# Optimization experiments

Measured on AMD Instinct MI355X. Metric: run time of the kernel, lower is better.

## Reference

```python
import jax, jax.numpy as jnp
from jax import lax

D_MODEL = 1024
BATCH = 8
SEQ = 4096
DEPTH = 1
DEC_BATCH = 16
DEC_SEQ = 16

N_MEM = 256
N_XHEADS = 4
XHEAD_DIM = D_MODEL // N_XHEADS
D_CONV = 512
CONV_WIDTH = 31
CONV_BUF = CONV_WIDTH - 1
D_RWKV = 1024
RWKV_HEAD = 64
RWKV_HEADS = D_RWKV // RWKV_HEAD
D_DECAY_LORA = 64
D_AAA_LORA = 64
D_GATE_LORA = 128
N_BRANCH = 2
D_FF = -(-8 * D_MODEL // (3 * 256)) * 256
EPS_RMS = 1e-6
EPS_LN = 1e-5
EPS_GN = RWKV_HEAD * 1e-5
D_SHIFT = 3 * D_RWKV + D_DECAY_LORA + D_AAA_LORA + D_GATE_LORA
OFF_RWKV = 2 * D_CONV
OFF_GATE = OFF_RWKV + D_SHIFT
D_IN = OFF_GATE + N_BRANCH * D_MODEL


def _rms(x, g):
    xf = x.astype(jnp.float32)
    y = xf * lax.rsqrt(jnp.mean(xf * xf, -1, keepdims=True) + EPS_RMS) * g.astype(jnp.float32)
    return y.astype(x.dtype)


def _layernorm(x, g, b):
    xf = x.astype(jnp.float32)
    mu = jnp.mean(xf, -1, keepdims=True)
    var = jnp.mean(jnp.square(xf - mu), -1, keepdims=True)
    return ((xf - mu) * lax.rsqrt(var + EPS_LN) * g.astype(jnp.float32) + b.astype(jnp.float32)).astype(x.dtype)


def _wkv7(r, w, k, v, kk, a, s0):
    def step(S, inp):
        r_t, w_t, k_t, v_t, kk_t, a_t = inp
        sa = jnp.einsum('bhvk,bhk->bhv', S, -kk_t)
        S = (S * w_t[:, :, None, :] + sa[..., None] * (kk_t * a_t)[:, :, None, :]
             + v_t[..., None] * k_t[:, :, None, :])
        return S, jnp.einsum('bhvk,bhk->bhv', S, r_t)
    xs = tuple(jnp.moveaxis(t, 1, 0) for t in (r, w, k, v, kk, a))
    s_fin, ys = lax.scan(step, s0, xs)
    return jnp.moveaxis(ys, 0, 1), s_fin


def _mixer(xn, conv_buf, shift_buf, wkv_state, p):
    f32 = jnp.float32
    B, T, _ = xn.shape
    proj = xn @ p["w_in"]
    conv_in = proj[..., :OFF_RWKV]
    pr = proj[..., OFF_RWKV:OFF_GATE]
    gates = jax.nn.sigmoid(proj[..., OFF_GATE:])

    u = conv_in[..., :D_CONV] * jax.nn.sigmoid(conv_in[..., D_CONV:])
    u_pad = jnp.concatenate([conv_buf.astype(u.dtype), u], 1)
    c = lax.conv_general_dilated(u_pad, p["w_dw"][:, None, :], (1,), 'VALID',
                                 dimension_numbers=('NWC', 'WIO', 'NWC'),
                                 feature_group_count=D_CONV) + p["b_dw"]
    c = _layernorm(c, p["ln_conv_g"], p["ln_conv_b"])
    conv_out = jax.nn.silu(c) @ p["w_o_conv"]
    new_conv = u_pad[:, -CONV_BUF:]

    pr_prev = jnp.concatenate([shift_buf.astype(pr.dtype), pr[:, :-1]], 1)
    pm = pr + (pr_prev - pr) * p["mu_shift"]
    new_shift = pr[:, -1:]
    o1 = D_RWKV; o2 = 2 * D_RWKV; o3 = 3 * D_RWKV
    o4 = o3 + D_DECAY_LORA; o5 = o4 + D_AAA_LORA
    r, k, v, wd, ad, gd = jnp.split(pm, [o1, o2, o3, o4, o5], -1)
    w_log = -jax.nn.softplus(-(p["w0"] + jnp.tanh(wd) @ p["w_up"]).astype(f32)) - 0.5
    decay = jnp.exp(-jnp.exp(w_log))
    a = jax.nn.sigmoid((p["a0"] + ad @ p["a_up"]).astype(f32))
    g = jax.nn.sigmoid(gd) @ p["g_up"]
    hs = (B, T, RWKV_HEADS, RWKV_HEAD)
    kf = k.astype(f32)
    kk = (kf * p["k_k"].astype(f32)).reshape(hs)
    kk = kk / jnp.maximum(jnp.sqrt(jnp.sum(kk * kk, -1, keepdims=True)), 1e-12)
    kf = kf * (1.0 + (a - 1.0) * p["k_a"].astype(f32))
    rh = r.astype(f32).reshape(hs)
    kh = kf.reshape(hs)
    vh = v.astype(f32).reshape(hs)
    y, new_wkv = _wkv7(rh, decay.reshape(hs), kh, vh, kk, a.reshape(hs), wkv_state.astype(f32))
    mu = jnp.mean(y, -1, keepdims=True)
    var = jnp.mean(jnp.square(y - mu), -1, keepdims=True)
    y = ((y - mu) * lax.rsqrt(var + EPS_GN)).reshape(B, T, D_RWKV)
    y = y * p["ln_x_g"].astype(f32) + p["ln_x_b"].astype(f32)
    bonus = jnp.sum(rh * kh * p["r_k"].astype(f32), -1, keepdims=True) * vh
    y = y + bonus.reshape(B, T, D_RWKV)
    rwkv_out = (y.astype(xn.dtype) * g) @ p["w_o_rwkv"]

    merged = gates[..., :D_MODEL] * conv_out + gates[..., D_MODEL:] * rwkv_out
    return merged @ p["w_out"], new_conv, new_shift, new_wkv.astype(xn.dtype)


def _mem_kv(mem, g_mem, w_k_mem, w_v_mem):
    B = mem.shape[0]
    mn = _rms(mem, g_mem)
    mk = (mn @ w_k_mem).reshape(B, N_MEM, N_XHEADS, XHEAD_DIM)
    mv = (mn @ w_v_mem).reshape(B, N_MEM, N_XHEADS, XHEAD_DIM)
    return mk, mv


def _cross_attn(xn, mem_k, mem_v, w_q_x, w_o_x):
    B, T, _ = xn.shape
    q = (xn @ w_q_x).reshape(B, T, N_XHEADS, XHEAD_DIM)
    s = jnp.einsum('bthd,bmhd->bhtm', q, mem_k.astype(q.dtype)).astype(jnp.float32) * (XHEAD_DIM ** -0.5)
    pw = jax.nn.softmax(s, -1).astype(xn.dtype)
    o = jnp.einsum('bhtm,bmhd->bthd', pw, mem_v.astype(xn.dtype)).reshape(B, T, D_MODEL)
    return o @ w_o_x


def _swiglu(xn, w_gate, w_up, w_down):
    return (jax.nn.silu(xn @ w_gate) * (xn @ w_up)) @ w_down


def _layer(x, mem_k, mem_v, conv_buf, shift_buf, wkv_state, p):
    mix, new_conv, new_shift, new_wkv = _mixer(_rms(x, p["g_norm_mix"]), conv_buf, shift_buf, wkv_state, p)
    h = x + mix
    h = h + _cross_attn(_rms(h, p["g_norm_x"]), mem_k, mem_v, p["w_q_x"], p["w_o_x"])
    h = h + _swiglu(_rms(h, p["g_norm_ffn"]), p["w_ffn_gate"], p["w_ffn_up"], p["w_ffn_down"])
    return h, new_conv, new_shift, new_wkv


def setup_inputs(seed: int = 0) -> dict:
    key = jax.random.key(seed)
    ks = iter(jax.random.split(key, 64))
    f32 = jnp.float32
    L = DEPTH
    D = D_MODEL

    def nrm(shape, scale):
        return jax.random.normal(next(ks), shape, f32) * scale

    def gain(shape):
        return 1.0 + nrm(shape, 0.02)

    def unif(shape, lo, hi):
        return jax.random.uniform(next(ks), shape, f32, lo, hi)

    return {
        "x_prompt": nrm((BATCH, SEQ, D), 1.0),
        "x_sample": nrm((DEC_BATCH, DEC_SEQ, D), 1.0),
        "cache_mem_k": nrm((L, DEC_BATCH, N_MEM, N_XHEADS, XHEAD_DIM), 1.0),
        "cache_mem_v": nrm((L, DEC_BATCH, N_MEM, N_XHEADS, XHEAD_DIM), 1.0),
        "state_conv": nrm((L, DEC_BATCH, CONV_BUF, D_CONV), 0.5),
        "state_shift": nrm((L, DEC_BATCH, 1, D_SHIFT), 1.0),
        "state_wkv": nrm((L, DEC_BATCH, RWKV_HEADS, RWKV_HEAD, RWKV_HEAD), 1.0),
        "mem_prompt": nrm((BATCH, N_MEM, D), 1.0),
        "g_norm_mix": gain((L, D)),
        "w_in": nrm((L, D, D_IN), D ** -0.5),
        "mu_shift": unif((L, D_SHIFT), 0.0, 1.0),
        "w_dw": nrm((L, CONV_WIDTH, D_CONV), CONV_WIDTH ** -0.5),
        "b_dw": nrm((L, D_CONV), 0.02),
        "ln_conv_g": gain((L, D_CONV)),
        "ln_conv_b": nrm((L, D_CONV), 0.02),
        "w_o_conv": nrm((L, D_CONV, D), D_CONV ** -0.5),
        "w0": unif((L, D_RWKV), -3.0, 1.0),
        "w_up": nrm((L, D_DECAY_LORA, D_RWKV), 0.5 * D_DECAY_LORA ** -0.5),
        "a0": nrm((L, D_RWKV), 0.1),
        "a_up": nrm((L, D_AAA_LORA, D_RWKV), 0.5 * D_AAA_LORA ** -0.5),
        "g_up": nrm((L, D_GATE_LORA, D_RWKV), D_GATE_LORA ** -0.5),
        "k_k": 0.85 + nrm((L, D_RWKV), 0.02),
        "k_a": gain((L, D_RWKV)),
        "r_k": nrm((L, RWKV_HEADS, RWKV_HEAD), 0.1),
        "ln_x_g": gain((L, D_RWKV)),
        "ln_x_b": nrm((L, D_RWKV), 0.02),
        "w_o_rwkv": nrm((L, D_RWKV, D), D_RWKV ** -0.5),
        "w_out": nrm((L, D, D), D ** -0.5),
        "g_norm_x": gain((L, D)),
        "g_mem": gain((L, D)),
        "w_q_x": nrm((L, D, D), D ** -0.5),
        "w_k_mem": nrm((L, D, D), D ** -0.5),
        "w_v_mem": nrm((L, D, D), D ** -0.5),
        "w_o_x": nrm((L, D, D), D ** -0.5),
        "g_norm_ffn": gain((L, D)),
        "w_ffn_gate": nrm((L, D, D_FF), D ** -0.5),
        "w_ffn_up": nrm((L, D, D_FF), D ** -0.5),
        "w_ffn_down": nrm((L, D_FF, D), D_FF ** -0.5),
        "g_norm_final": gain((D,)),
    }


def reference(x_prompt, x_sample, cache_mem_k, cache_mem_v, state_conv, state_shift, state_wkv, mem_prompt,
              g_norm_mix, w_in, mu_shift, w_dw, b_dw, ln_conv_g, ln_conv_b, w_o_conv,
              w0, w_up, a0, a_up, g_up, k_k, k_a, r_k, ln_x_g, ln_x_b, w_o_rwkv, w_out,
              g_norm_x, g_mem, w_q_x, w_k_mem, w_v_mem, w_o_x,
              g_norm_ffn, w_ffn_gate, w_ffn_up, w_ffn_down, g_norm_final):
    Bp = x_prompt.shape[0]
    dt = x_prompt.dtype
    hp, hs = x_prompt, x_sample
    mk_l, mv_l, cp_l, sp_l, wp_l, cs_l, ss_l, ws_l = [], [], [], [], [], [], [], []
    for i in range(DEPTH):
        p = {
            "g_norm_mix": g_norm_mix[i], "w_in": w_in[i], "mu_shift": mu_shift[i],
            "w_dw": w_dw[i], "b_dw": b_dw[i], "ln_conv_g": ln_conv_g[i], "ln_conv_b": ln_conv_b[i],
            "w_o_conv": w_o_conv[i], "w0": w0[i], "w_up": w_up[i], "a0": a0[i], "a_up": a_up[i],
            "g_up": g_up[i], "k_k": k_k[i], "k_a": k_a[i], "r_k": r_k[i], "ln_x_g": ln_x_g[i],
            "ln_x_b": ln_x_b[i], "w_o_rwkv": w_o_rwkv[i], "w_out": w_out[i],
            "g_norm_x": g_norm_x[i], "w_q_x": w_q_x[i], "w_o_x": w_o_x[i],
            "g_norm_ffn": g_norm_ffn[i], "w_ffn_gate": w_ffn_gate[i], "w_ffn_up": w_ffn_up[i],
            "w_ffn_down": w_ffn_down[i],
        }
        mk, mv = _mem_kv(mem_prompt, g_mem[i], w_k_mem[i], w_v_mem[i])
        conv0 = jnp.zeros((Bp, CONV_BUF, D_CONV), dt)
        shift0 = jnp.zeros((Bp, 1, D_SHIFT), dt)
        wkv0 = jnp.zeros((Bp, RWKV_HEADS, RWKV_HEAD, RWKV_HEAD), jnp.float32)
        hp, cp, sp, wp = _layer(hp, mk, mv, conv0, shift0, wkv0, p)
        hs, cs, ss, ws = _layer(hs, cache_mem_k[i], cache_mem_v[i], state_conv[i], state_shift[i],
                                state_wkv[i], p)
        mk_l.append(mk); mv_l.append(mv); cp_l.append(cp); sp_l.append(sp); wp_l.append(wp)
        cs_l.append(cs); ss_l.append(ss); ws_l.append(ws)
    y_prompt = _rms(hp, g_norm_final)
    y_sample = _rms(hs, g_norm_final)
    mem_k_prompt = jnp.stack(mk_l)
    mem_v_prompt = jnp.stack(mv_l)
    conv_prompt = jnp.stack(cp_l)
    shift_prompt = jnp.stack(sp_l)
    wkv_prompt = jnp.stack(wp_l)
    conv_sample = jnp.stack(cs_l)
    shift_sample = jnp.stack(ss_l)
    wkv_sample = jnp.stack(ws_l)
    return (y_prompt, y_sample, mem_k_prompt, mem_v_prompt, conv_prompt, shift_prompt, wkv_prompt,
            conv_sample, shift_sample, wkv_sample)
```

## Files before the change

kernel.hip:

```cpp
#include <hip/hip_runtime.h>
#include <hip/hip_cooperative_groups.h>
#include <cstdio>
namespace cg = cooperative_groups;

#define LAS __attribute__((address_space(3)))
typedef unsigned short bf16_t;
typedef short bf16x8 __attribute__((ext_vector_type(8)));
typedef float f32x4 __attribute__((ext_vector_type(4)));
typedef unsigned u32x4 __attribute__((ext_vector_type(4)));
typedef unsigned u32x2 __attribute__((ext_vector_type(2)));
typedef float f32x2 __attribute__((ext_vector_type(2)));

constexpr int D = 1024, MP = 32768, MS = 256, M = MP + MS, MPAD = M + 256;
constexpr int DSH = 3328, DCV = 512, DFF = 2816;
constexpr int VTLD = 24 * 256;
constexpr int LDS_ST = 132608, LDS_BYTES = LDS_ST + 64;
constexpr int NPHASE = 16;

constexpr size_t O_MK = (size_t)M * D, O_MV = O_MK + 2048 * 1024, O_CP = O_MV + 2048 * 1024, O_SP = O_CP + 8 * 30 * 512,
                 O_WP = O_SP + 8 * 3328, O_CS = O_WP + 8 * 16 * 4096, O_SS = O_CS + 16 * 30 * 512, O_WS = O_SS + 16 * 3328;

enum { I_XP = 0, I_XS, I_CK, I_CV, I_SCONV, I_SSHIFT, I_SWKV, I_MEM, I_GMIX, I_WIN, I_MU, I_WDW, I_BDW, I_LCG, I_LCB, I_WOC, I_W0, I_WUP, I_A0, I_AUP,
       I_GUP, I_KK, I_KA, I_RK, I_LXG, I_LXB, I_WOR, I_WOUT, I_GX, I_GMEM, I_WQ, I_WK, I_WV, I_WOX, I_GFFN, I_WFG, I_WFU, I_WFD, I_GFIN, N_IN };

// ... 317 lines not shown
        FOR_ROWS { ROWDEF rsv[ai][m] = p.ss2[row]; }
        FOR_ROWS { ROWDEF
            const float rs = rsqrtf(rsv[ai][m] * (1.f / 1024.f) + 1e-6f);
            const f32x4 g0 = acc[ai][0][m][0] * rs, g1 = acc[ai][0][m][1] * rs, u0 = acc[ai][1][m][0] * rs, u1 = acc[ai][1][m][1] * rs;
            *(u32x4*)(p.hid + row * DFF + u.pn * 128 + cw) = pack8(g0 * sigm4(g0) * u0, g1 * sigm4(g1) * u1);
        }
    } break;
    default: break;
    }
}

__device__ __forceinline__ void gemm_phase(LAS unsigned char* lds, CParams& p, const Job& jb) {
    const int tid = tid_opaque(), wid = __builtin_amdgcn_readfirstlane(tid >> 6), lane = tid & 63, wr = wid >> 2, wc = wid & 3, fr = lane & 15, fq = lane >> 4;
    Sched S; S.init(jb);
    const int K = jb.K, nt = K / BK, lda = jb.lda, ldb = jb.ldb;
    unsigned voffA[2], voffB[2];
#pragma unroll
    for (int i = 0; i < 2; ++i) { int R, C; stage_rc(tid * 16 + i * 8192, R, C); const int Rb = (R & ~31) + perm32(R & 31);
        voffA[i] = (unsigned)(R * lda + C) * 2u; voffB[i] = (unsigned)(Rb * ldb + C) * 2u; }
    const size_t kstep = (size_t)(BK * 2);
    const size_t hstepA = (size_t)HALF * lda * 2, hstepB = (size_t)HALF * ldb * 2;
    const unsigned ldsw = (unsigned)wid * 1024u;
    const int aoff = lds_byte(wr * 64 + fr, fq * 8), boff = lds_byte(wc * 32 + fr, fq * 8);
#define PG8_SA(b, h) (((b) * 2 + (h)) * HTB)
#define PG8_SB(b, h) ((4 + (b) * 2 + (h)) * HTB)
#define PG8_STAGE(bufoff, gbase, voff) do { _Pragma("unroll") for (int _i = 0; _i < 2; ++_i) \
        __builtin_amdgcn_global_load_lds((const unsigned*)((const char*)(gbase) + (voff)[_i]), (LAS unsigned*)(lds + (bufoff) + ldsw + _i * 8192), 16, 0, 0); } while (0)
#define PG8_LDA(dst, b, h) do { _Pragma("unroll") for (int m = 0; m < 4; ++m) _Pragma("unroll") for (int k = 0; k < 2; ++k) dst[m][k] = *(const LAS bf16x8*)(lds + PG8_SA(b, h) + aoff + m * 2048 + k * 1024); } while (0)
#define PG8_LDB(dst, b, h) do { _Pragma("unroll") for (int n = 0; n < 2; ++n) _Pragma("unroll") for (int k = 0; k < 2; ++k) dst[n][k] = *(const LAS bf16x8*)(lds + PG8_SB(b, h) + boff + n * 2048 + k * 1024); } while (0)
#define PG8_MMA(ai, bj, At, Bt) do { __builtin_amdgcn_s_setprio(1); _Pragma("unroll") for (int m = 0; m < 4; ++m) _Pragma("unroll") for (int n = 0; n < 2; ++n) _Pragma("unroll") for (int k = 0; k < 2; ++k) \
        acc[ai][bj][m][n] = __builtin_amdgcn_mfma_f32_16x16x32_bf16(Bt[n][k], At[m][k], acc[ai][bj][m][n], 0, 0, 0); __builtin_amdgcn_s_setprio(0); } while (0)
#define PG8_WAIT_V(n) asm volatile("s_waitcnt vmcnt(" #n ")" ::: "memory")
#define PG8_WAIT_L(n) asm volatile("s_waitcnt lgkmcnt(" #n ")" ::: "memory")
#define PG8_BAR __builtin_amdgcn_s_barrier()
#define PG8_SCHED __builtin_amdgcn_sched_barrier(0)
    Unit cur, nxt; int ui = 0;
    if (!S.next(0, cur)) return;
    f32x4 acc[2][2][4][2];
#pragma unroll
    for (int a = 0; a < 2; ++a)
#pragma unroll
        for (int b = 0; b < 2; ++b)
#pragma unroll
            for (int m = 0; m < 4; ++m)
#pragma unroll
                for (int n = 0; n < 2; ++n) acc[a][b][m][n] = (f32x4){0.f, 0.f, 0.f, 0.f};
    bf16x8 At[4][2], B0[2][2], B1[2][2];
    const char* cA = cur.A; const char* cB = cur.B;
    PG8_STAGE(PG8_SB(0, 0), cB, voffB); PG8_STAGE(PG8_SA(0, 0), cA, voffA); PG8_STAGE(PG8_SB(0, 1), cB + hstepB, voffB); PG8_STAGE(PG8_SA(0, 1), cA + hstepA, voffA);
    if (wr == 1) PG8_BAR;
    PG8_WAIT_V(4); PG8_BAR;
    PG8_STAGE(PG8_SB(1, 0), cB + kstep, voffB); PG8_STAGE(PG8_SA(1, 0), cA + kstep, voffA); PG8_STAGE(PG8_SB(1, 1), cB + hstepB + kstep, voffB);
    PG8_WAIT_V(6); PG8_BAR;
    for (;;) {
        const bool has_next = S.next(ui + 1, nxt);
        const char* nA = has_next ? nxt.A : cA; const char* nB = has_next ? nxt.B : cB;
        for (int t = 0; t < nt; t += 2) {
            const bool last = (t == nt - 2);
            const char* a1 = cA + (size_t)(t + 1) * kstep;
            const char* a2 = last ? nA : cA + (size_t)(t + 2) * kstep; const char* b2 = last ? nB : cB + (size_t)(t + 2) * kstep;
            const char* a3 = a2 + kstep; const char* b3 = b2 + kstep;
            PG8_LDB(B0, 0, 0); PG8_SCHED; PG8_LDA(At, 0, 0); PG8_STAGE(PG8_SA(1, 1), a1 + hstepA, voffA);
            PG8_WAIT_L(8); PG8_BAR; PG8_WAIT_L(0); PG8_MMA(0, 0, At, B0); PG8_BAR; PG8_SCHED;
            PG8_LDB(B1, 0, 1); PG8_STAGE(PG8_SB(0, 0), b2, voffB);
            PG8_BAR; PG8_WAIT_L(0); PG8_MMA(0, 1, At, B1); PG8_BAR;
            PG8_LDA(At, 0, 1); PG8_STAGE(PG8_SA(0, 0), a2, voffA);
            PG8_BAR; PG8_WAIT_L(0); PG8_MMA(1, 0, At, B0); PG8_BAR; PG8_SCHED;
            PG8_STAGE(PG8_SB(0, 1), b2 + hstepB, voffB);
            PG8_WAIT_V(6); PG8_BAR; PG8_MMA(1, 1, At, B1); PG8_BAR;
            PG8_LDB(B0, 1, 0); PG8_SCHED; PG8_LDA(At, 1, 0); PG8_STAGE(PG8_SA(0, 1), a2 + hstepA, voffA);
            PG8_WAIT_L(8); PG8_BAR; PG8_WAIT_L(0); PG8_MMA(0, 0, At, B0); PG8_BAR; PG8_SCHED;
            PG8_LDB(B1, 1, 1); PG8_STAGE(PG8_SB(1, 0), b3, voffB);
            PG8_BAR; PG8_WAIT_L(0); PG8_MMA(0, 1, At, B1); PG8_BAR;
            PG8_LDA(At, 1, 1); PG8_STAGE(PG8_SA(1, 0), a3, voffA);
            PG8_BAR; PG8_WAIT_L(0); PG8_MMA(1, 0, At, B0); PG8_BAR; PG8_SCHED;
            PG8_STAGE(PG8_SB(1, 1), b3 + hstepB, voffB);
            PG8_WAIT_V(6); PG8_BAR; PG8_MMA(1, 1, At, B1); PG8_BAR;
        }
        epilogue(cur.kind, p, acc, cur, wr, wc, fr, fq);
        if (!has_next) break;
#pragma unroll
        for (int a = 0; a < 2; ++a)
#pragma unroll
            for (int b = 0; b < 2; ++b)
#pragma unroll
                for (int m = 0; m < 4; ++m)
#pragma unroll
                    for (int n = 0; n < 2; ++n) acc[a][b][m][n] = (f32x4){0.f, 0.f, 0.f, 0.f};
        cur = nxt; cA = nA; cB = nB; ++ui;
    }
    PG8_WAIT_V(0);
    if (wr == 0) PG8_BAR;
    PG8_BAR;
}

__device__ __forceinline__ void convT(LAS float* tile, const float* src, const float* src2, int ldsrc, int K, int N, bf16_t* dst, int lddst, const float* scale, int mode) {
    const int tid = tid_opaque(), ntk = K / 64, ntn = N / 64, ntiles = ntk * ntn;
    float v[8];
    auto load_tile = [&](int t) {
        const int kt = t % ntk, nt_ = t / ntk, k0 = kt * 64, n0 = nt_ * 64;
        const float* s = src; int sc0 = n0;
        if (mode == 1 && n0 < 1024) { const int pn = n0 >> 8, w = n0 & 255, bj = w >> 7, c = w & 127; sc0 = bj * 512 + pn * 128 + c; }
        if (mode == 2) { const int pn = n0 >> 8, bj = (n0 >> 7) & 1, c = n0 & 127; sc0 = pn * 128 + c; s = bj ? src2 : src; }
#pragma unroll
        for (int i = 0; i < 8; ++i) { const int k = i * 8 + (tid >> 6), n = tid & 63;
            float x = __builtin_nontemporal_load(s + (size_t)(k0 + k) * ldsrc + sc0 + n); if (scale) x *= scale[k0 + k];
            v[i] = x; }
    };
    int t = blockIdx.x;
    if (t < ntiles) load_tile(t);
    for (; t < ntiles; t += gridDim.x) {
        const int kt = t % ntk, nt_ = t / ntk, k0 = kt * 64, n0 = nt_ * 64;
#pragma unroll
        for (int i = 0; i < 8; ++i) tile[(i * 8 + (tid >> 6)) * 65 + (tid & 63)] = v[i];
        __syncthreads();
        if (t + (int)gridDim.x < ntiles) load_tile(t + gridDim.x);
        { const int n = tid >> 3, kg = tid & 7; f32x4 a, b;
#pragma unroll
          for (int j = 0; j < 4; ++j) { a[j] = tile[(kg * 8 + j) * 65 + n]; b[j] = tile[(kg * 8 + 4 + j) * 65 + n]; }
          *(u32x4*)(dst + (size_t)(n0 + n) * lddst + k0 + kg * 8) = pack8(a, b); }
        __syncthreads();
    }
}

__device__ __forceinline__ void phase_prep(CParams& p, LAS unsigned char* lds) {
    const int tid = tid_opaque(), wid = tid >> 6, lane = tid & 63;
    const int gw = blockIdx.x * 8 + wid, nw = gridDim.x * 8;
    const size_t gt = (size_t)blockIdx.x * 512 + tid, ntot = (size_t)gridDim.x * 512;
    for (int row0 = gw; row0 < M + 2048; row0 += 2 * nw) {
        f32x4 v[2][4]; float ssq[2];
#pragma unroll
        for (int b = 0; b < 2; ++b) { const int rr = row0 + b * nw, row = rr < M + 2048 ? rr : row0;
            const float* src = row < MP ? p.in[I_XP] + (size_t)row * 1024 : (row < M ? p.in[I_XS] + (size_t)(row - MP) * 1024 : p.in[I_MEM] + (size_t)(row - M) * 1024);
#pragma unroll
            for (int i = 0; i < 4; ++i) v[b][i] = __builtin_nontemporal_load((const f32x4*)(src + lane * 4 + i * 256)); }
#pragma unroll
        for (int b = 0; b < 2; ++b) { float s = 0.f;
#pragma unroll
            for (int i = 0; i < 4; ++i) s += dot4(v[b][i], v[b][i]);
            ssq[b] = wave_sum(s); }
#pragma unroll
        for (int b = 0; b < 2; ++b) { const int row = row0 + b * nw;
            if (row < M + 2048) {
                bf16_t* dst = row < M ? p.xn + (size_t)row * 1024 : p.memn + (size_t)(row - M) * 1024;
                const float rs = rsqrtf(ssq[b] * (1.f / 1024.f) + 1e-6f);
#pragma unroll
                for (int i = 0; i < 4; ++i) { u32x2 w; w.x = pk2(v[b][i][0] * rs, v[b][i][1] * rs); w.y = pk2(v[b][i][2] * rs, v[b][i][3] * rs); *(u32x2*)(dst + lane * 4 + i * 256) = w; } } }
    }
    LAS float* tile = (LAS float*)lds;
    convT(tile, p.in[I_WIN], nullptr, 6400, 1024, 6400, p.WinT, 1024, p.in[I_GMIX], 1);
    convT(tile, p.in[I_WK], nullptr, 1024, 1024, 1024, p.WkvT, 1024, p.in[I_GMEM], 0);
    convT(tile, p.in[I_WV], nullptr, 1024, 1024, 1024, p.WkvT + (size_t)1024 * 1024, 1024, p.in[I_GMEM], 0);
    convT(tile, p.in[I_CV], nullptr, 1024, 16 * 256, 1024, p.VT + 8 * 256, VTLD, nullptr, 0);
    for (size_t i = gt; i < (size_t)16 * 256 * 1024 / 4; i += ntot) { const f32x4 v = NTL(f32x4, p.in[I_CK] + i * 4); u32x2 w; w.x = pk2(v[0], v[1]); w.y = pk2(v[2], v[3]); *(u32x2*)(p.Kb + (size_t)8 * 256 * 1024 + i * 4) = w; }
    for (size_t i = gt; i < (size_t)3072 * 128; i += ntot) { const int n = (int)(i >> 7), k = (int)(i & 127); float v = 0.f; bf16_t* d;
        if (n < 1024) { if (k < 64) v = p.in[I_WUP][k * 1024 + n]; d = p.Wea + i; }
        else if (n < 2048) { if (k >= 64) v = p.in[I_AUP][(k - 64) * 1024 + (n - 1024)]; d = p.Wea + i; }
        else { v = p.in[I_GUP][k * 1024 + (n - 2048)]; d = p.Wg + (i - (size_t)2048 * 128); }
        *d = f2bf(v); }
    if (blockIdx.x == 0) for (int i = tid; i < XCD_BAR_WORDS; i += 512) p.bar[i] = 0u;
    for (size_t i = gt; i < (size_t)M; i += ntot) { p.ss1[i] = 0.f; p.ss2[i] = 0.f; p.ss3[i] = 0.f; }
    for (size_t i = gt; i < (size_t)M * 4; i += ntot) p.psum[i] = 0.f;
}

__device__ __forceinline__ void phase_conv(CParams& p, LAS unsigned char* lds) {
    const int tid = tid_opaque(), wid = tid >> 6, lane = tid & 63;
    const int gw = blockIdx.x * 8 + wid, nw = gridDim.x * 8;
    const size_t gt = (size_t)blockIdx.x * 512 + tid, ntot = (size_t)gridDim.x * 512;
    LAS float* wl = (LAS float*)lds;
    for (int i = tid; i < 31 * 512; i += 512) wl[i] = p.in[I_WDW][i];
    __syncthreads();
    const int ch0 = lane * 8;
    const f32x4 bd0 = *(const f32x4*)(p.in[I_BDW] + ch0), bd1 = *(const f32x4*)(p.in[I_BDW] + ch0 + 4);
    const f32x4 lg0 = *(const f32x4*)(p.in[I_LCG] + ch0), lg1 = *(const f32x4*)(p.in[I_LCG] + ch0 + 4);
    const f32x4 lb0 = *(const f32x4*)(p.in[I_LCB] + ch0), lb1 = *(const f32x4*)(p.in[I_LCB] + ch0 + 4);
    auto finish = [&](f32x4 c0, f32x4 c1, int mm) {
        const float mean = wave_sum((c0[0] + c0[1]) + (c0[2] + c0[3]) + (c1[0] + c1[1]) + (c1[2] + c1[3])) * (1.f / 512.f);
        c0 -= mean; c1 -= mean;
        const float var = wave_sum(dot4(c0, c0) + dot4(c1, c1)) * (1.f / 512.f);
        const float rstd = rsqrtf(var + 1e-5f);
        c0 = c0 * rstd * lg0 + lb0; c1 = c1 * rstd * lg1 + lb1;
        *(u32x4*)(p.sconv + (size_t)mm * DCV + ch0) = pack8(c0 * sigm4(c0), c1 * sigm4(c1));
    };
    auto boundary_token = [&](const int mm, const int tt, const int sidx, const bool prompt) {
        f32x4 c0 = bd0, c1 = bd1;
#pragma unroll 1
        for (int j0 = 0; j0 < 32; j0 += 8) {
            u32x4 xr[8]; f32x4 s0[8], s1[8];
#pragma unroll
            for (int jj = 0; jj < 8; ++jj) { const int j = j0 + jj; const bool ok = j < 31 && tt + j >= 30; xr[jj] = *(const u32x4*)(p.u + (size_t)(ok ? mm + j - 30 : mm) * DCV + ch0); }
            if (!prompt) {
#pragma unroll
                for (int jj = 0; jj < 8; ++jj) { const int j = j0 + jj, i = tt + j; const bool ok = j < 31 && i < 30;
                    const float* sp = p.in[I_SCONV] + ((size_t)sidx * 30 + (ok ? i : 0)) * 512 + ch0; s0[jj] = *(const f32x4*)sp; s1[jj] = *(const f32x4*)(sp + 4); }
            }
#pragma unroll
            for (int jj = 0; jj < 8; ++jj) { const int j = j0 + jj; const float f = (j < 31 && tt + j >= 30) ? 1.f : 0.f; const int jc = j < 31 ? j : 30; f32x4 x0, x1; unpack8(xr[jj], x0, x1);
                const f32x4 w0 = *(const LAS f32x4*)(wl + jc * 512 + ch0), w1 = *(const LAS f32x4*)(wl + jc * 512 + ch0 + 4);
                c0 += x0 * (w0 * f); c1 += x1 * (w1 * f);
                if (!prompt) { const float g = (j < 31 && tt + j < 30) ? 1.f : 0.f; c0 += s0[jj] * (w0 * g); c1 += s1[jj] * (w1 * g); } }
        }
        finish(c0, c1, mm);
    };
    for (int mp = gw; mp < MP / 2; mp += nw) {
        const int m = mp * 2, t = m & 4095;
        if (t >= 30) {
            u32x4 xr[32];
            const bf16_t* up = p.u + (size_t)(m - 30) * DCV + ch0;
#pragma unroll
            for (int j = 0; j < 32; ++j) xr[j] = *(const u32x4*)(up + (size_t)j * DCV);
            f32x4 a0 = bd0, a1 = bd1, b0 = bd0, b1 = bd1, x0, x1, y0, y1;
            unpack8(xr[0], x0, x1);
#pragma unroll
            for (int j = 0; j < 31; ++j) {
                unpack8(xr[j + 1], y0, y1);
                const f32x4 w0 = *(const LAS f32x4*)(wl + j * 512 + ch0), w1 = *(const LAS f32x4*)(wl + j * 512 + ch0 + 4);
                a0 += x0 * w0; a1 += x1 * w1; b0 += y0 * w0; b1 += y1 * w1;
                x0 = y0; x1 = y1;
            }
            finish(a0, a1, m); finish(b0, b1, m + 1);
        } else { boundary_token(m, t, 0, true); boundary_token(m + 1, t + 1, 0, true); }
    }
    for (int st = wid * (int)gridDim.x + (int)blockIdx.x; st < MS; st += nw) boundary_token(MP + st, st & 15, st >> 4, false);
    for (size_t i = gt; i < (size_t)8 * 30 * 512; i += ntot) { const int ch = (int)(i & 511), r = (int)((i >> 9) % 30), b = (int)(i / (30 * 512));
        p.out[O_CP + i] = bf2f(p.u[((size_t)b * 4096 + 4066 + r) * DCV + ch]); }
    for (size_t i = gt; i < (size_t)16 * 30 * 512; i += ntot) { const int ch = (int)(i & 511), r = (int)((i >> 9) % 30), s = (int)(i / (30 * 512));
        p.out[O_CS + i] = r < 14 ? p.in[I_SCONV][((size_t)s * 30 + 16 + r) * 512 + ch] : bf2f(p.u[((size_t)MP + s * 16 + (r - 14)) * DCV + ch]); }
    for (size_t i = gt; i < (size_t)24 * DSH; i += ntot) { const int sq = (int)(i / DSH), c = (int)(i % DSH);
        if (sq < 8) p.out[O_SP + i] = bf2f(p.pr[((size_t)sq * 4096 + 4095) * DSH + c]);
        else p.out[O_SS + (i - (size_t)8 * DSH)] = bf2f(p.pr[((size_t)MP + (sq - 8) * 16 + 15) * DSH + c]); }
    for (size_t it = gt; it < (size_t)M * 32; it += ntot) {
        const int m = (int)(it >> 5), c8 = (int)(it & 31) * 8, col = 3072 + c8;
        const bool prompt = m < MP; const int t = prompt ? (m & 4095) : ((m - MP) & 15); const int s = prompt ? 0 : ((m - MP) >> 4);
        f32x4 x0, x1, q0, q1;
        unpack8(*(const u32x4*)(p.pr + (size_t)m * DSH + col), x0, x1);
        if (t > 0) unpack8(*(const u32x4*)(p.pr + (size_t)(m - 1) * DSH + col), q0, q1);
        else if (!prompt) { const float* sp = p.in[I_SSHIFT] + (size_t)s * DSH + col; q0 = *(const f32x4*)sp; q1 = *(const f32x4*)(sp + 4); }
        else { q0 = (f32x4){0.f, 0.f, 0.f, 0.f}; q1 = q0; }
        const f32x4 m0 = *(const f32x4*)(p.in[I_MU] + col), m1 = *(const f32x4*)(p.in[I_MU] + col + 4);
        x0 = x0 + (q0 - x0) * m0; x1 = x1 + (q1 - x1) * m1;
        if (c8 < 64) {
#pragma unroll
            for (int j = 0; j < 4; ++j) { x0[j] = tanhf(x0[j]); x1[j] = tanhf(x1[j]); }
        } else if (c8 >= 128) { x0 = sigm4(x0); x1 = sigm4(x1); }
        *(u32x4*)(p.lin + (size_t)m * 256 + c8) = pack8(x0, x1);
    }
}

struct LRaw { u32x4 r0, k0, v0, r1, k1, v1, a, e; };
struct ScanOps { f32x4 r0, r1, w0, w1, k0, k1, n0, n1, b0, b1; float v; };
__device__ __forceinline__ void scan_ld(ScanOps& o, const LAS float* sl, const LAS float* vp) {
    o.r0 = *(const LAS f32x4*)(sl); o.r1 = *(const LAS f32x4*)(sl + 32); o.w0 = *(const LAS f32x4*)(sl + 64); o.w1 = *(const LAS f32x4*)(sl + 96);
    o.k0 = *(const LAS f32x4*)(sl + 128); o.k1 = *(const LAS f32x4*)(sl + 160); o.n0 = *(const LAS f32x4*)(sl + 192); o.n1 = *(const LAS f32x4*)(sl + 224);
    o.b0 = *(const LAS f32x4*)(sl + 256); o.b1 = *(const LAS f32x4*)(sl + 288); o.v = *vp;
}
constexpr int SCH = 32, SBUF = SCH * 1536;
constexpr int YP_OFF = 2 * SBUF + 1536, YP_BYTES = 16 * 1024;
__device__ __forceinline__ void phase_scan(CParams& p, LAS unsigned char* lds) {
    const int tid = tid_opaque(), wid = __builtin_amdgcn_readfirstlane(tid >> 6), lane = tid & 63;
    const bool loader = wid >= 4;
    for (int item = blockIdx.x; item < 768; item += gridDim.x) {
        const bool prompt = item < 256; const int it = prompt ? item : item - 256; const int chain = it >> 1, hf = it & 1;
        const int b = chain >> 4, h = chain & 15;
        const int T = prompt ? 4096 : 16; const size_t m0 = prompt ? (size_t)b * 4096 : (size_t)MP + b * 16;
        const int nch = (T + SCH - 1) / SCH;
        if (loader) {
            const int lw = wid - 4, sl = lane >> 3, g = lane & 7, ch0 = h * 64 + 8 * g;
            const float* mu = p.in[I_MU];
            const f32x4 mur0 = *(const f32x4*)(mu + ch0), mur1 = *(const f32x4*)(mu + ch0 + 4), muk0 = *(const f32x4*)(mu + 1024 + ch0), muk1 = *(const f32x4*)(mu + 1024 + ch0 + 4),
                        muv0 = *(const f32x4*)(mu + 2048 + ch0), muv1 = *(const f32x4*)(mu + 2048 + ch0 + 4);
            const f32x4 kkc0 = *(const f32x4*)(p.in[I_KK] + ch0), kkc1 = *(const f32x4*)(p.in[I_KK] + ch0 + 4), kac0 = *(const f32x4*)(p.in[I_KA] + ch0), kac1 = *(const f32x4*)(p.in[I_KA] + ch0 + 4),
                        rkc0 = *(const f32x4*)(p.in[I_RK] + ch0), rkc1 = *(const f32x4*)(p.in[I_RK] + ch0 + 4);
            LRaw cur, nxt;
            auto load_chunk = [&](int c, LRaw& L) {
                const int t = c * SCH + lw * 8 + sl; const size_t m = m0 + t, mp = t > 0 ? m - 1 : m;
                const bf16_t* pc = p.pr + m * DSH + ch0; const bf16_t* pp = p.pr + mp * DSH + ch0;
                L.r0 = *(const u32x4*)pc; L.k0 = *(const u32x4*)(pc + 1024); L.v0 = *(const u32x4*)(pc + 2048);
                L.r1 = *(const u32x4*)pp; L.k1 = *(const u32x4*)(pp + 1024); L.v1 = *(const u32x4*)(pp + 2048);
                L.a = *(const u32x4*)(p.abuf + m * 1024 + ch0); L.e = *(const u32x4*)(p.ebuf + m * 1024 + ch0);
            };
            auto process = [&](int c, const LRaw& L) {
                const int sidx = lw * 8 + sl, t = c * SCH + sidx; const size_t m = m0 + t;
                f32x4 r0, r1, k0, k1, v0, v1, pr0, pr1, pk0, pk1, pv0, pv1, a0, a1, e0, e1;
                unpack8(L.r0, r0, r1); unpack8(L.k0, k0, k1); unpack8(L.v0, v0, v1); unpack8(L.r1, pr0, pr1); unpack8(L.k1, pk0, pk1); unpack8(L.v1, pv0, pv1);
                unpack8(L.a, a0, a1); unpack8(L.e, e0, e1);
                if (c == 0 && lw == 0) {
                    f32x4 q[6];
#pragma unroll
                    for (int i = 0; i < 6; ++i) q[i] = (f32x4){0.f, 0.f, 0.f, 0.f};
                    if (!prompt) { const float* sp = p.in[I_SSHIFT] + (size_t)b * DSH + ch0;
                        q[0] = *(const f32x4*)sp; q[1] = *(const f32x4*)(sp + 4); q[2] = *(const f32x4*)(sp + 1024); q[3] = *(const f32x4*)(sp + 1028); q[4] = *(const f32x4*)(sp + 2048); q[5] = *(const f32x4*)(sp + 2052); }
                    if (sl == 0) { pr0 = q[0]; pr1 = q[1]; pk0 = q[2]; pk1 = q[3]; pv0 = q[4]; pv1 = q[5]; }
                }
                r0 = r0 + (pr0 - r0) * mur0; r1 = r1 + (pr1 - r1) * mur1; k0 = k0 + (pk0 - k0) * muk0; k1 = k1 + (pk1 - k1) * muk1; v0 = v0 + (pv0 - v0) * muv0; v1 = v1 + (pv1 - v1) * muv1;
                f32x4 w0, w1;
#pragma unroll
                for (int i = 0; i < 4; ++i) { w0[i] = __expf(-e0[i]); w1[i] = __expf(-e1[i]); }
                f32x4 kk0 = k0 * kkc0, kk1 = k1 * kkc1;
                const float n2 = reduce8(dot4(kk0, kk0) + dot4(kk1, kk1)), inv = 1.f / fmaxf(sqrtf(n2), 1e-12f);
                kk0 = kk0 * inv; kk1 = kk1 * inv;
                const f32x4 k20 = k0 * (1.f + (a0 - 1.f) * kac0), k21 = k1 * (1.f + (a1 - 1.f) * kac1), bb0 = kk0 * a0, bb1 = kk1 * a1;
                const float rks = reduce8(dot4(r0 * k20, rkc0) + dot4(r1 * k21, rkc1));
                if (g == 0 && hf == 0 && t < T) p.rk[m * 16 + h] = rks;
                LAS float* so = (LAS float*)(lds + (c & 1) * SBUF + sidx * 1536) + 8 * g;
                *(LAS f32x4*)(so) = r0; *(LAS f32x4*)(so + 4) = r1; *(LAS f32x4*)(so + 64) = w0; *(LAS f32x4*)(so + 68) = w1;
                *(LAS f32x4*)(so + 128) = k20; *(LAS f32x4*)(so + 132) = k21; *(LAS f32x4*)(so + 192) = -kk0; *(LAS f32x4*)(so + 196) = -kk1;
                *(LAS f32x4*)(so + 256) = bb0; *(LAS f32x4*)(so + 260) = bb1; *(LAS f32x4*)(so + 320) = v0; *(LAS f32x4*)(so + 324) = v1;
            };
            const int L = lw * 64 + lane;
            auto reduce_y = [&](int buf, int t0) {
                const LAS float* yb = (const LAS float*)(lds + YP_OFF + buf * YP_BYTES);
#pragma unroll
                for (int i = 0; i < 2; ++i) { const int idx = i * 256 + L, step = idx >> 5, r = idx & 31;
                    const f32x4 a = *(const LAS f32x4*)(yb + idx * 8), bq = *(const LAS f32x4*)(yb + idx * 8 + 4);
                    const float y = ((a[0] + a[1]) + (a[2] + a[3])) + ((bq[0] + bq[1]) + (bq[2] + bq[3]));
                    p.ybuf[(m0 + t0 + step) * 1024 + h * 64 + hf * 32 + r] = f2bf(y); }
            };
            load_chunk(0, cur);
            if (nch > 1) load_chunk(1, nxt);
            process(0, cur);
            __syncthreads();
            for (int c = 0; c < nch; ++c) {
                const int nst = (T - c * SCH) < SCH ? (T - c * SCH) : SCH;
                if (c + 1 < nch) {
                    cur = nxt;
                    if (c + 2 < nch) load_chunk(c + 2, nxt);
                    process(c + 1, cur);
                }
                if (c > 0) reduce_y(1, (c - 1) * SCH + 16);
                __syncthreads();
                if (nst > 16) { reduce_y(0, c * SCH); __syncthreads(); }
            }
            { const int lastn = T - (nch - 1) * SCH; if (lastn > 16) reduce_y(1, (nch - 1) * SCH + 16); else reduce_y(0, (nch - 1) * SCH); }
            __syncthreads();
        } else {
            __builtin_amdgcn_s_setprio(3);
            const int j = lane & 7, row = hf * 32 + wid * 8 + (lane >> 3);
            f32x2 S[4];
#pragma unroll
            for (int i = 0; i < 4; ++i) S[i] = (f32x2){0.f, 0.f};
            if (!prompt) { const float* sp = p.in[I_SWKV] + ((size_t)chain * 64 + row) * 64; const f32x4 a = *(const f32x4*)(sp + 4 * j), bq = *(const f32x4*)(sp + 32 + 4 * j);
                S[0] = a.lo; S[1] = a.hi; S[2] = bq.lo; S[3] = bq.hi; }
            __syncthreads();
            for (int c = 0; c < nch; ++c) {
                const LAS float* base = (const LAS float*)(lds + (c & 1) * SBUF) + 4 * j;
                const LAS float* vb = (const LAS float*)(lds + (c & 1) * SBUF) + 320 + row;
                const int nst = (T - c * SCH) < SCH ? (T - c * SCH) : SCH;
                ScanOps cur, nxt;
                scan_ld(cur, base, vb);
                for (int g16 = 0; g16 < nst; g16 += 16) {
                    unsigned ywb = (unsigned)(YP_OFF + (g16 >> 4) * YP_BYTES + (wid * 64 + lane) * 4);
                    asm volatile("" : "+v"(ywb));
                    LAS float* yw = (LAS float*)(lds + ywb);
#pragma unroll
                    for (int s16 = 0; s16 < 16; ++s16) {
                        scan_ld(nxt, base + (g16 + s16 + 1) * 384, vb + (g16 + s16 + 1) * 384);
                        f32x2 d = S[0] * cur.n0.lo; d = S[1] * cur.n0.hi + d; d = S[2] * cur.n1.lo + d; d = S[3] * cur.n1.hi + d;
                        const float sa = reduce8(d.x + d.y);
                        const f32x2 sa2 = (f32x2){sa, sa}, v2 = (f32x2){cur.v, cur.v};
                        S[0] = S[0] * cur.w0.lo + (cur.b0.lo * sa2 + cur.k0.lo * v2);
                        S[1] = S[1] * cur.w0.hi + (cur.b0.hi * sa2 + cur.k0.hi * v2);
                        S[2] = S[2] * cur.w1.lo + (cur.b1.lo * sa2 + cur.k1.lo * v2);
                        S[3] = S[3] * cur.w1.hi + (cur.b1.hi * sa2 + cur.k1.hi * v2);
                        f32x2 e = S[0] * cur.r0.lo; e = S[1] * cur.r0.hi + e; e = S[2] * cur.r1.lo + e; e = S[3] * cur.r1.hi + e;
                        yw[s16 * 256] = e.x + e.y;
                        cur = nxt;
                    }
                    __syncthreads();
                }
            }
            float* so = p.out + (prompt ? O_WP : O_WS) + ((size_t)chain * 64 + row) * 64;
            *(f32x4*)(so + 4 * j) = (f32x4){S[0].x, S[0].y, S[1].x, S[1].y}; *(f32x4*)(so + 32 + 4 * j) = (f32x4){S[2].x, S[2].y, S[3].x, S[3].y};
            __builtin_amdgcn_s_setprio(0);
            __syncthreads();
        }
    }
}

__device__ __forceinline__ void phase_yn(CParams& p, LAS unsigned char* lds) {
    const int tid = tid_opaque(), wid = tid >> 6, lane = tid & 63;
    const int gw = blockIdx.x * 8 + wid, nw = gridDim.x * 8;
    {
        const int half = gw & 1, c0 = half * 512 + lane * 8, h = c0 >> 6;
        const f32x4 mu0 = *(const f32x4*)(p.in[I_MU] + 2048 + c0), mu1 = *(const f32x4*)(p.in[I_MU] + 2048 + c0 + 4);
        const f32x4 lg0 = *(const f32x4*)(p.in[I_LXG] + c0), lg1 = *(const f32x4*)(p.in[I_LXG] + c0 + 4);
        const f32x4 lb0 = *(const f32x4*)(p.in[I_LXB] + c0), lb1 = *(const f32x4*)(p.in[I_LXB] + c0 + 4);
        for (int it0 = gw; it0 < M * 2; it0 += 2 * nw) {
            u32x4 yr[2], vc[2], vp[2]; f32x4 q0[2], q1[2]; float rkv[2]; bool val[2], usef[2];
#pragma unroll
            for (int b = 0; b < 2; ++b) {
                const int it = it0 + b * nw; val[b] = it < M * 2; const int m = val[b] ? (it >> 1) : 0;
                const bool prompt = m < MP; const int t = prompt ? (m & 4095) : ((m - MP) & 15); const int sq = prompt ? 0 : ((m - MP) >> 4);
                yr[b] = *(const u32x4*)(p.ybuf + (size_t)m * 1024 + c0);
                vc[b] = NTL(u32x4, p.pr + (size_t)m * DSH + 2048 + c0);
                vp[b] = NTL(u32x4, p.pr + (size_t)(t > 0 ? m - 1 : m) * DSH + 2048 + c0);
                usef[b] = (t == 0);
                q0[b] = (f32x4){0.f, 0.f, 0.f, 0.f}; q1[b] = q0[b];
                if (t == 0 && !prompt) { const float* sp = p.in[I_SSHIFT] + (size_t)sq * DSH + 2048 + c0; q0[b] = *(const f32x4*)sp; q1[b] = *(const f32x4*)(sp + 4); }
                rkv[b] = p.rk[(size_t)m * 16 + h];
            }
#pragma unroll
            for (int b = 0; b < 2; ++b) {
                const int it = it0 + b * nw; const int m = it >> 1;
                f32x4 y0, y1, v0, v1, w0, w1; unpack8(yr[b], y0, y1); unpack8(vc[b], v0, v1); unpack8(vp[b], w0, w1);
                if (usef[b]) { w0 = q0[b]; w1 = q1[b]; }
                const float mean = reduce8((y0[0] + y0[1]) + (y0[2] + y0[3]) + (y1[0] + y1[1]) + (y1[2] + y1[3])) * (1.f / 64.f);
                y0 -= mean; y1 -= mean;
                const float rstd = rsqrtf(reduce8(dot4(y0, y0) + dot4(y1, y1)) * (1.f / 64.f) + 64e-5f);
                v0 = v0 + (w0 - v0) * mu0; v1 = v1 + (w1 - v1) * mu1;
                y0 = y0 * rstd * lg0 + lb0 + v0 * rkv[b]; y1 = y1 * rstd * lg1 + lb1 + v1 * rkv[b];
                if (val[b]) *(u32x4*)(p.ybuf + (size_t)m * 1024 + c0) = pack8(y0, y1);
            }
        }
    }
    LAS float* tile = (LAS float*)lds;
    convT(tile, p.in[I_WOC], nullptr, 1024, 512, 1024, p.WocT, 512, nullptr, 0);
    convT(tile, p.in[I_WOR], nullptr, 1024, 1024, 1024, p.WorT, 1024, nullptr, 0);
    convT(tile, p.in[I_WOUT], nullptr, 1024, 1024, 1024, p.WoutT, 1024, nullptr, 0);
    convT(tile, p.in[I_WQ], nullptr, 1024, 1024, 1024, p.WqT, 1024, p.in[I_GX], 0);
    convT(tile, p.in[I_WOX], nullptr, 1024, 1024, 1024, p.WoxT, 1024, nullptr, 0);
    convT(tile, p.in[I_WFG], p.in[I_WFU], 2816, 1024, 5632, p.WguT, 1024, p.in[I_GFFN], 2);
    convT(tile, p.in[I_WFD], nullptr, 1024, 2816, 1024, p.WdT, 2816, nullptr, 0);
}

__device__ __forceinline__ void phase_final(CParams& p) {
    const int tid = tid_opaque(), wid = tid >> 6, lane = tid & 63;
    const int gw = blockIdx.x * 8 + wid, nw = gridDim.x * 8;
    f32x4 gfin[4];
#pragma unroll
    for (int i = 0; i < 4; ++i) gfin[i] = *(const f32x4*)(p.in[I_GFIN] + lane * 4 + i * 256);
    for (int row0 = gw; row0 < M; row0 += 2 * nw) {
        f32x4 v[2][4]; float sv[2];
#pragma unroll
        for (int b = 0; b < 2; ++b) { const int rr = row0 + b * nw, row = rr < M ? rr : row0;
#pragma unroll
            for (int i = 0; i < 4; ++i) v[b][i] = __builtin_nontemporal_load((const f32x4*)(p.out + (size_t)row * 1024 + lane * 4 + i * 256)); }
#pragma unroll
        for (int b = 0; b < 2; ++b) { float q = 0.f;
#pragma unroll
            for (int i = 0; i < 4; ++i) q += dot4(v[b][i], v[b][i]);
            sv[b] = wave_sum(q); }
#pragma unroll
        for (int b = 0; b < 2; ++b) { const int row = row0 + b * nw;
            if (row < M) { const float rs = rsqrtf(sv[b] * (1.f / 1024.f) + 1e-6f);
#pragma unroll
                for (int i = 0; i < 4; ++i) __builtin_nontemporal_store(v[b][i] * rs * gfin[i], (f32x4*)(p.out + (size_t)row * 1024 + lane * 4 + i * 256)); } }
    }
}


enum { NK_EA = 0, NK_G, NK_CONV, NK_RWKV, NK_OUT, NK_Q, NK_OX, NK_FFN1, NK_DOWN };
__device__ __forceinline__ u32x2 pack4(f32x4 v) { u32x2 w; w.x = pk2(v[0], v[1]); w.y = pk2(v[2], v[3]); return w; }
__device__ __forceinline__ f32x4 unpack4w(u32x2 w) { return (f32x4){bf_lo(w.x), bf_hi(w.x), bf_lo(w.y), bf_hi(w.y)}; }
__device__ __forceinline__ void narrow_job(CParams& p, LAS unsigned char* lds, const int nk, const bf16_t* A, const int lda, const int K, const bf16_t* B, const int ldb, const int nstrips) {
    const int tid = tid_opaque(), wid = __builtin_amdgcn_readfirstlane(tid >> 6), lane = tid & 63, fr = lane & 15, fq = lane >> 4, kh = wid >> 2, wq = wid & 3;
    LAS f32x4* red = (LAS f32x4*)lds;
    const int KH = K / 2, nks = KH / 32;
    for (int uidx = blockIdx.x; uidx < nstrips * 4; uidx += gridDim.x) {
        const int strip = uidx >> 2, rq = uidx & 3, c0 = strip * 16;
        const bf16_t* b0p; const bf16_t* b1p;
        if (nk == NK_FFN1) { const int pn = c0 >> 7, w = c0 & 127; b0p = B + (size_t)(pn * 256 + w + fr) * ldb + 8 * fq + kh * KH; b1p = b0p + (size_t)128 * ldb; }
        else { b0p = B + (size_t)(c0 + fr) * ldb + 8 * fq + kh * KH; b1p = b0p; }
        const size_t row = (size_t)MP + rq * 64 + wq * 16 + fr;
        const bf16_t* ap = A + row * lda + 8 * fq + kh * KH;
        f32x4 acc0 = (f32x4){0.f, 0.f, 0.f, 0.f}, acc1 = acc0;
        for (int kb = 0; kb < nks; kb += 8) {
            {
                bf16x8 av[8], bv[8], cv[8];
#pragma unroll
                for (int i = 0; i < 8; ++i) if (kb + i < nks) { av[i] = *(const bf16x8*)(ap + (kb + i) * 32); bv[i] = *(const bf16x8*)(b0p + (kb + i) * 32); if (nk == NK_FFN1) cv[i] = *(const bf16x8*)(b1p + (kb + i) * 32); }
#pragma unroll
                for (int i = 0; i < 8; ++i) if (kb + i < nks) { acc0 = __builtin_amdgcn_mfma_f32_16x16x32_bf16(bv[i], av[i], acc0, 0, 0, 0);
                    if (nk == NK_FFN1) acc1 = __builtin_amdgcn_mfma_f32_16x16x32_bf16(cv[i], av[i], acc1, 0, 0, 0); }
            }
        }
        if (kh == 1) { red[(wq * 64 + lane) * 2] = acc0; if (nk == NK_FFN1) red[(wq * 64 + lane) * 2 + 1] = acc1; }
        __syncthreads();
        if (kh == 0) {
            const f32x4 v = acc0 + red[(wq * 64 + lane) * 2]; const int c = c0 + 4 * fq;
            switch (nk) {
            case NK_EA: {
                if (c < 1024) { const f32x4 bias = *(const f32x4*)(p.in[I_W0] + c); *(u32x2*)(p.ebuf + row * 1024 + c) = pack4(sigm4(v + bias) * 0.60653066f); }
                else { const f32x4 bias = *(const f32x4*)(p.in[I_A0] + (c - 1024)); *(u32x2*)(p.abuf + row * 1024 + (c - 1024)) = pack4(sigm4(v + bias)); }
            } break;
            case NK_G: { bf16_t* yp = p.ybuf + row * 1024 + c; const f32x4 y = unpack4w(*(const u32x2*)yp); *(u32x2*)yp = pack4(y * v); } break;
            case NK_CONV: { const f32x4 g1 = unpack4w(*(const u32x2*)(p.gates + row * 2048 + c)); *(u32x2*)(p.tmp + row * 1024 + c) = pack4(g1 * v); } break;
            case NK_RWKV: { const f32x4 g2 = unpack4w(*(const u32x2*)(p.gates + row * 2048 + 1024 + c)), tq = unpack4w(*(const u32x2*)(p.tmp + row * 1024 + c));
                *(u32x2*)(p.merged + row * 1024 + c) = pack4(tq + g2 * v); } break;
            case NK_OUT: case NK_OX: {
                const float* rp = (nk == NK_OUT) ? p.in[I_XS] + (row - MP) * 1024 + c : p.out + row * 1024 + c;
                const f32x4 h = *(const f32x4*)rp + v;
                *(f32x4*)(p.out + row * 1024 + c) = h; *(u32x2*)(p.hb + row * 1024 + c) = pack4(h);
                float sq = dot4(h, h); sq += __shfl_xor(sq, 16); sq += __shfl_xor(sq, 32);
                if (fq == 0) unsafeAtomicAdd((nk == NK_OUT ? p.ss1 : p.ss2) + row, sq);
            } break;
            case NK_DOWN: { float* hp = p.out + row * 1024 + c; *(f32x4*)hp = *(const f32x4*)hp + v; } break;
            case NK_Q: { const float rs = rsqrtf(p.ss1[row] * (1.f / 1024.f) + 1e-6f); *(u32x2*)(p.q + row * 1024 + c) = pack4(v * rs); } break;
            case NK_FFN1: { const float rs = rsqrtf(p.ss2[row] * (1.f / 1024.f) + 1e-6f); const f32x4 g = v * rs, uu = (acc1 + red[(wq * 64 + lane) * 2 + 1]) * rs;
                *(u32x2*)(p.hid + row * DFF + c) = pack4(g * sigm4(g) * uu); } break;
            default: break;
            }
        }
        __syncthreads();
    }
}

__device__ __forceinline__ void narrow_attn(CParams& p) {
    const int tid = tid_opaque(), wid = __builtin_amdgcn_readfirstlane(tid >> 6), lane = tid & 63, fr = lane & 15, fq = lane >> 4;
    for (int pair = blockIdx.x; pair < 64; pair += gridDim.x) {
        const int sq = pair >> 2, h = pair & 3; const size_t row = (size_t)MP + sq * 16 + fr;
        {
            const bf16_t* ap = p.q + row * 1024 + h * 256 + 8 * fq;
            bf16x8 av[8], bv[2][8];
#pragma unroll
            for (int k = 0; k < 8; ++k) av[k] = *(const bf16x8*)(ap + k * 32);
#pragma unroll
            for (int u = 0; u < 2; ++u) { const bf16_t* bp = p.Kb + ((size_t)(8 + sq) * 256 + (wid * 2 + u) * 16 + fr) * 1024 + h * 256 + 8 * fq;
#pragma unroll
                for (int k = 0; k < 8; ++k) bv[u][k] = *(const bf16x8*)(bp + k * 32); }
#pragma unroll
            for (int u = 0; u < 2; ++u) {
                f32x4 acc = (f32x4){0.f, 0.f, 0.f, 0.f};
#pragma unroll
                for (int k = 0; k < 8; ++k) acc = __builtin_amdgcn_mfma_f32_16x16x32_bf16(bv[u][k], av[k], acc, 0, 0, 0);
                f32x4 e;
#pragma unroll
// ... 148 lines not shown
```

Before: 2.681 ms.

## Batch loads in K-cache conversion and token-shift loops, drop scan priority boost

The cache-key bf16 conversion loop now issues four strided loads before any packing or stores. The token-shift/activation loop now processes two items per iteration, loading everything up front and reading the previous row without a branch. Both aim to put more memory requests in flight per thread. The s_setprio raise around the scan compute waves is also removed, which changes how those waves are scheduled against the loader waves and may help or hurt the scan's latency-critical recurrence.

```diff
diff --git a/kernel.hip b/kernel.hip
--- a/kernel.hip
+++ b/kernel.hip
@@ -493,7 +493,13 @@
     convT(tile, p.in[I_WK], nullptr, 1024, 1024, 1024, p.WkvT, 1024, p.in[I_GMEM], 0);
     convT(tile, p.in[I_WV], nullptr, 1024, 1024, 1024, p.WkvT + (size_t)1024 * 1024, 1024, p.in[I_GMEM], 0);
     convT(tile, p.in[I_CV], nullptr, 1024, 16 * 256, 1024, p.VT + 8 * 256, VTLD, nullptr, 0);
-    for (size_t i = gt; i < (size_t)16 * 256 * 1024 / 4; i += ntot) { const f32x4 v = NTL(f32x4, p.in[I_CK] + i * 4); u32x2 w; w.x = pk2(v[0], v[1]); w.y = pk2(v[2], v[3]); *(u32x2*)(p.Kb + (size_t)8 * 256 * 1024 + i * 4) = w; }
+    for (size_t i0 = gt; i0 < (size_t)16 * 256 * 1024 / 4; i0 += 4 * ntot) {
+        f32x4 v[4];
+#pragma unroll
+        for (int b = 0; b < 4; ++b) { const size_t i = i0 + b * ntot; v[b] = NTL(f32x4, p.in[I_CK] + (i < (size_t)16 * 256 * 1024 / 4 ? i : i0) * 4); }
+#pragma unroll
+        for (int b = 0; b < 4; ++b) { const size_t i = i0 + b * ntot; if (i < (size_t)16 * 256 * 1024 / 4) { u32x2 w; w.x = pk2(v[b][0], v[b][1]); w.y = pk2(v[b][2], v[b][3]); *(u32x2*)(p.Kb + (size_t)8 * 256 * 1024 + i * 4) = w; } }
+    }
     for (size_t i = gt; i < (size_t)3072 * 128; i += ntot) { const int n = (int)(i >> 7), k = (int)(i & 127); float v = 0.f; bf16_t* d;
         if (n < 1024) { if (k < 64) v = p.in[I_WUP][k * 1024 + n]; d = p.Wea + i; }
         else if (n < 2048) { if (k >= 64) v = p.in[I_AUP][(k - 64) * 1024 + (n - 1024)]; d = p.Wea + i; }
@@ -570,21 +576,32 @@
     for (size_t i = gt; i < (size_t)24 * DSH; i += ntot) { const int sq = (int)(i / DSH), c = (int)(i % DSH);
         if (sq < 8) p.out[O_SP + i] = bf2f(p.pr[((size_t)sq * 4096 + 4095) * DSH + c]);
         else p.out[O_SS + (i - (size_t)8 * DSH)] = bf2f(p.pr[((size_t)MP + (sq - 8) * 16 + 15) * DSH + c]); }
-    for (size_t it = gt; it < (size_t)M * 32; it += ntot) {
-        const int m = (int)(it >> 5), c8 = (int)(it & 31) * 8, col = 3072 + c8;
-        const bool prompt = m < MP; const int t = prompt ? (m & 4095) : ((m - MP) & 15); const int s = prompt ? 0 : ((m - MP) >> 4);
-        f32x4 x0, x1, q0, q1;
-        unpack8(*(const u32x4*)(p.pr + (size_t)m * DSH + col), x0, x1);
-        if (t > 0) unpack8(*(const u32x4*)(p.pr + (size_t)(m - 1) * DSH + col), q0, q1);
-        else if (!prompt) { const float* sp = p.in[I_SSHIFT] + (size_t)s * DSH + col; q0 = *(const f32x4*)sp; q1 = *(const f32x4*)(sp + 4); }
-        else { q0 = (f32x4){0.f, 0.f, 0.f, 0.f}; q1 = q0; }
-        const f32x4 m0 = *(const f32x4*)(p.in[I_MU] + col), m1 = *(const f32x4*)(p.in[I_MU] + col + 4);
-        x0 = x0 + (q0 - x0) * m0; x1 = x1 + (q1 - x1) * m1;
-        if (c8 < 64) {
-#pragma unroll
-            for (int j = 0; j < 4; ++j) { x0[j] = tanhf(x0[j]); x1[j] = tanhf(x1[j]); }
-        } else if (c8 >= 128) { x0 = sigm4(x0); x1 = sigm4(x1); }
-        *(u32x4*)(p.lin + (size_t)m * 256 + c8) = pack8(x0, x1);
+    for (size_t it0 = gt; it0 < (size_t)M * 32; it0 += 2 * ntot) {
+        u32x4 xc[2], xp[2]; f32x4 q0[2], q1[2], mu0[2], mu1[2]; bool val[2], first[2];
+#pragma unroll
+        for (int b = 0; b < 2; ++b) {
+            const size_t it = it0 + b * ntot; val[b] = it < (size_t)M * 32; const size_t itc = val[b] ? it : it0;
+            const int m = (int)(itc >> 5), c8 = (int)(itc & 31) * 8, col = 3072 + c8;
+            const bool prompt = m < MP; const int t = prompt ? (m & 4095) : ((m - MP) & 15); const int s = prompt ? 0 : ((m - MP) >> 4);
+            xc[b] = *(const u32x4*)(p.pr + (size_t)m * DSH + col);
+            xp[b] = *(const u32x4*)(p.pr + (size_t)(t > 0 ? m - 1 : m) * DSH + col);
+            first[b] = (t == 0);
+            q0[b] = (f32x4){0.f, 0.f, 0.f, 0.f}; q1[b] = q0[b];
+            if (t == 0 && !prompt) { const float* sp = p.in[I_SSHIFT] + (size_t)s * DSH + col; q0[b] = *(const f32x4*)sp; q1[b] = *(const f32x4*)(sp + 4); }
+            mu0[b] = *(const f32x4*)(p.in[I_MU] + col); mu1[b] = *(const f32x4*)(p.in[I_MU] + col + 4);
+        }
+#pragma unroll
+        for (int b = 0; b < 2; ++b) {
+            const size_t it = it0 + b * ntot; const int m = (int)(it >> 5), c8 = (int)(it & 31) * 8;
+            f32x4 x0, x1, w0, w1; unpack8(xc[b], x0, x1); unpack8(xp[b], w0, w1);
+            if (first[b]) { w0 = q0[b]; w1 = q1[b]; }
+            x0 = x0 + (w0 - x0) * mu0[b]; x1 = x1 + (w1 - x1) * mu1[b];
+            if (c8 < 64) {
+#pragma unroll
+                for (int j = 0; j < 4; ++j) { x0[j] = tanhf(x0[j]); x1[j] = tanhf(x1[j]); }
+            } else if (c8 >= 128) { x0 = sigm4(x0); x1 = sigm4(x1); }
+            if (val[b]) *(u32x4*)(p.lin + (size_t)m * 256 + c8) = pack8(x0, x1);
+        }
     }
 }
 
@@ -675,7 +692,6 @@
             { const int lastn = T - (nch - 1) * SCH; if (lastn > 16) reduce_y(1, (nch - 1) * SCH + 16); else reduce_y(0, (nch - 1) * SCH); }
             __syncthreads();
         } else {
-            __builtin_amdgcn_s_setprio(3);
             const int j = lane & 7, row = hf * 32 + wid * 8 + (lane >> 3);
             f32x2 S[4];
 #pragma unroll
@@ -712,7 +728,6 @@
             }
             float* so = p.out + (prompt ? O_WP : O_WS) + ((size_t)chain * 64 + row) * 64;
             *(f32x4*)(so + 4 * j) = (f32x4){S[0].x, S[0].y, S[1].x, S[1].y}; *(f32x4*)(so + 32 + 4 * j) = (f32x4){S[2].x, S[2].y, S[3].x, S[3].y};
-            __builtin_amdgcn_s_setprio(0);
             __syncthreads();
         }
     }
```

Result: no change. 2.645 ms (-1.4%).
